# Optimization experiments

Hardware: AMD Instinct MI355X
Metric: run time of the kernel (lower is better)

## Reference

```python
import jax, jax.numpy as jnp
from jax import lax
import numpy as np

D_MODEL = 2048
BATCH = 4
SEQ = 4096
DEPTH = 4

PLE_DIM = 256
D_FF = 4 * D_MODEL
EPS = 1e-6
NEG = -1e30
FORCE_BONUS = 1e6

LRU_WIDTH = D_MODEL // 2
LRU_HEADS = 16
LRU_HEAD_DIM = LRU_WIDTH // LRU_HEADS
CONV_WIDTH = 4
LRU_C = 8.0
POOL_WIDTH = D_MODEL // 2
POOL_WINDOWS = (2, 4, 8, 16)
POOL_GROUPS = len(POOL_WINDOWS)
POOL_GROUP_DIM = POOL_WIDTH // POOL_GROUPS
AB_IN = 2 * LRU_WIDTH + POOL_WIDTH
AB_MIX = LRU_WIDTH + POOL_WIDTH

N_HEADS = 16
HEAD_DIM = D_MODEL // N_HEADS
N_KV = 4
HPG = N_HEADS // N_KV
KV_WIDTH = N_KV * HEAD_DIM
CMP_LEN = 32
CMP_STRIDE = 16
CMP_HIDDEN = 512
SEL_LEN = 64
SEL_TOPN = 16
WINDOW = 512
N_BRANCH = 3
Q_BLOCK = 32
C_MIX = N_HEADS * HEAD_DIM
C_IN = C_MIX + 6 * KV_WIDTH + N_BRANCH * N_HEADS

N_EVEN = (DEPTH + 1) // 2
N_ODD = DEPTH // 2


def rmsnorm(x, g):
    xf = x.astype(jnp.float32)
    y = xf * lax.rsqrt(jnp.mean(xf * xf, axis=-1, keepdims=True) + EPS)
    return (y * g.astype(jnp.float32)).astype(x.dtype)


def alibi_slopes():
    h = jnp.arange(1, N_HEADS + 1, dtype=jnp.float32)
    return jnp.exp2(-8.0 * h / N_HEADS).reshape(N_KV, HPG)


def causal_conv(x, w, b):
    S = x.shape[1]
    xp = jnp.pad(x, ((0, 0), (CONV_WIDTH - 1, 0), (0, 0)))
    out = b
    for k in range(CONV_WIDTH):
        out = out + xp[:, k:k + S] * w[k]
    return out


def _lin_combine(c1, c2):
    a1, b1 = c1
    a2, b2 = c2
    return a1 * a2, a2 * b1 + b2


def rg_lru(x, w_r, b_r, w_i, b_i, lam):
    B, S, W = x.shape
    xf = x.astype(jnp.float32)
    xh = xf.reshape(B, S, LRU_HEADS, LRU_HEAD_DIM)
    r = jax.nn.sigmoid(jnp.einsum('bshi,hij->bshj', xh, w_r.astype(jnp.float32)).reshape(B, S, W) + b_r.astype(jnp.float32))
    i = jax.nn.sigmoid(jnp.einsum('bshi,hij->bshj', xh, w_i.astype(jnp.float32)).reshape(B, S, W) + b_i.astype(jnp.float32))
    log_a = -LRU_C * r * jax.nn.softplus(-lam.astype(jnp.float32))
    a = jnp.exp(log_a)
    bvals = jnp.sqrt(-jnp.expm1(2.0 * log_a)) * (i * xf)
    _, h = lax.associative_scan(_lin_combine, (a, bvals), axis=1)
    return h.astype(x.dtype)


def pool_mixer(u, w, scale):
    B, S, _ = u.shape
    ug = u.astype(jnp.float32).reshape(B, S, POOL_GROUPS, POOL_GROUP_DIM)
    cs = jnp.cumsum(ug, axis=1)
    t = jnp.arange(S)
    outs = []
    for g, win in enumerate(POOL_WINDOWS):
        c = cs[:, :, g]
        prev = jnp.pad(c, ((0, 0), (win, 0), (0, 0)))[:, :S]
        cnt = jnp.minimum(t + 1, win).astype(jnp.float32)[None, :, None]
        outs.append((c - prev) / cnt - ug[:, :, g])
    d = jnp.stack(outs, axis=2)
    y = jnp.einsum('bsgi,gij->bsgj', d, w.astype(jnp.float32)).reshape(B, S, POOL_WIDTH)
    return (y * scale.astype(jnp.float32)).astype(u.dtype)


def ab_mixer(hn, w_in, conv_w, conv_b, w_r, b_r, w_i, b_i, lam, pool_w, pool_scale, w_out):
    z = hn @ w_in
    xr, gate, u = jnp.split(z, [LRU_WIDTH, 2 * LRU_WIDTH], axis=-1)
    xr = causal_conv(xr, conv_w, conv_b)
    y_lru = rg_lru(xr, w_r, b_r, w_i, b_i, lam) * jax.nn.gelu(gate)
    y_pool = pool_mixer(u, pool_w, pool_scale)
    return jnp.concatenate([y_lru, y_pool], axis=-1) @ w_out


def compress(kv, pos, w1, w2):
    S = kv.shape[1]
    n_cmp = (S - CMP_LEN) // CMP_STRIDE + 1
    idx = jnp.arange(n_cmp)[:, None] * CMP_STRIDE + jnp.arange(CMP_LEN)[None, :]
    blocks = kv[:, idx] + pos[None, None, :, None, :]
    hid = jax.nn.gelu(jnp.einsum('bnlgd,ldf->bngf', blocks, w1))
    return jnp.einsum('bngf,fd->bngd', hid, w2)


def nsa_mixer(hn, w_in, pos_k, w1_k, w2_k, pos_v, w1_v, w2_v, w_out):
    B, S, _ = hn.shape
    z = hn @ w_in
    splits = np.cumsum([C_MIX] + [KV_WIDTH] * 6).tolist()
    q, kc, vc, ks, vs, kw, vw, gl = jnp.split(z, splits, axis=-1)
    q = q.reshape(B, S, N_KV, HPG, HEAD_DIM) * (HEAD_DIM ** -0.5)
    kv_shape = (B, S, N_KV, HEAD_DIM)
    kc, vc, ks, vs, kw, vw = [a.reshape(kv_shape) for a in (kc, vc, ks, vs, kw, vw)]
    gates = jax.nn.sigmoid(gl.astype(jnp.float32)).reshape(B, S, N_BRANCH, N_KV, HPG)

    k_cmp = compress(kc, pos_k, w1_k, w2_k).astype(jnp.float32)
    v_cmp = compress(vc, pos_v, w1_v, w2_v).astype(jnp.float32)
    n_cmp = k_cmp.shape[1]
    n_sel = S // SEL_LEN
    top_n = min(SEL_TOPN, n_sel)
    cmp_start = jnp.arange(n_cmp) * CMP_STRIDE
    cmp_end = cmp_start + CMP_LEN - 1
    sel_start = jnp.arange(n_sel) * SEL_LEN
    ov = ((cmp_start[:, None] < sel_start[None, :] + SEL_LEN) & (cmp_start[:, None] + CMP_LEN > sel_start[None, :])).astype(jnp.float32)
    ks_blocks = ks.reshape(B, n_sel, SEL_LEN, N_KV, HEAD_DIM).transpose(0, 3, 1, 2, 4)
    vs_blocks = vs.reshape(B, n_sel, SEL_LEN, N_KV, HEAD_DIM).transpose(0, 3, 1, 2, 4)
    kw_pad = jnp.pad(kw, ((0, 0), (WINDOW, 0), (0, 0), (0, 0)))
    vw_pad = jnp.pad(vw, ((0, 0), (WINDOW, 0), (0, 0), (0, 0)))
    slopes = alibi_slopes()
    n_qblk = S // Q_BLOCK
    q_blocks = q.reshape(B, n_qblk, Q_BLOCK, N_KV, HPG, HEAD_DIM).swapaxes(0, 1)
    g_blocks = gates.reshape(B, n_qblk, Q_BLOCK, N_BRANCH, N_KV, HPG).swapaxes(0, 1)
    bi = jnp.arange(B)[:, None, None, None]
    gi = jnp.arange(N_KV)[None, :, None, None]
    jj = jnp.arange(n_sel)

    def one_block(args):
        blk, qb, gb = args
        t0 = blk * Q_BLOCK
        t = t0 + jnp.arange(Q_BLOCK)
        qf = qb.astype(jnp.float32)
        dist_c = (t[:, None] - cmp_end[None, :]).astype(jnp.float32)
        valid_c = dist_c >= 0
        s_c = jnp.einsum('bqghd,bngd->bghqn', qf, k_cmp) - slopes[None, :, :, None, None] * dist_c
        s_c = jnp.where(valid_c, s_c, NEG)
        p_c = jnp.where(valid_c, jax.nn.softmax(s_c, axis=-1), 0.0)
        o_c = jnp.einsum('bghqn,bngd->bqghd', p_c, v_cmp)
        imp = jnp.einsum('bghqn,nm->bgqm', p_c, ov)
        cur = t // SEL_LEN
        forced = (jj[None, :] == 0) | (jj[None, :] == cur[:, None]) | (jj[None, :] == cur[:, None] - 1)
        causal_s = sel_start[None, :] <= t[:, None]
        imp = jnp.where(forced, imp + FORCE_BONUS, imp)
        imp = jnp.where(causal_s, imp, NEG)
        _, idx = lax.top_k(imp, top_n)
        k_g = ks_blocks[bi, gi, idx].astype(jnp.float32)
        v_g = vs_blocks[bi, gi, idx].astype(jnp.float32)
        pos = idx[..., None] * SEL_LEN + jnp.arange(SEL_LEN)
        dist_s = (t[None, None, :, None, None] - pos).astype(jnp.float32)[:, :, None]
        s_s = jnp.einsum('bqghd,bgqnkd->bghqnk', qf, k_g) - slopes[None, :, :, None, None, None] * dist_s
        s_s = jnp.where(dist_s >= 0, s_s, NEG).reshape(B, N_KV, HPG, Q_BLOCK, top_n * SEL_LEN)
        p_s = jax.nn.softmax(s_s, axis=-1).reshape(B, N_KV, HPG, Q_BLOCK, top_n, SEL_LEN)
        o_s = jnp.einsum('bghqnk,bgqnkd->bqghd', p_s, v_g)
        kwb = lax.dynamic_slice_in_dim(kw_pad, t0, WINDOW + Q_BLOCK, axis=1).astype(jnp.float32)
        vwb = lax.dynamic_slice_in_dim(vw_pad, t0, WINDOW + Q_BLOCK, axis=1).astype(jnp.float32)
        s_pos = t0 - WINDOW + jnp.arange(WINDOW + Q_BLOCK)
        dist_w = t[:, None] - s_pos[None, :]
        valid_w = (dist_w >= 0) & (dist_w < WINDOW) & (s_pos[None, :] >= 0)
        s_w = jnp.einsum('bqghd,bkgd->bghqk', qf, kwb) - slopes[None, :, :, None, None] * dist_w.astype(jnp.float32)
        p_w = jax.nn.softmax(jnp.where(valid_w, s_w, NEG), axis=-1)
        o_w = jnp.einsum('bghqk,bkgd->bqghd', p_w, vwb)
        o = gb[:, :, 0, :, :, None] * o_c + gb[:, :, 1, :, :, None] * o_s + gb[:, :, 2, :, :, None] * o_w
        return o.astype(hn.dtype)

    o = lax.map(one_block, (jnp.arange(n_qblk), q_blocks, g_blocks))
    o = o.swapaxes(0, 1).reshape(B, S, C_MIX)
    return o @ w_out


def setup_inputs(seed: int = 0) -> dict:
    key = jax.random.key(seed)
    keys = iter(jax.random.split(key, 48))

    def nrm(shape, scale):
        return jax.random.normal(next(keys), shape, jnp.float32) * scale

    def gain(shape):
        return 1.0 + nrm(shape, 0.05)

    u = jax.random.uniform(next(keys), (N_EVEN, LRU_WIDTH), jnp.float32, 0.9, 0.999)
    s = u ** (1.0 / LRU_C)
    lam = jnp.log(s) - jnp.log1p(-s)
    return {
        'x': nrm((BATCH, SEQ, D_MODEL), 1.0),
        'p': nrm((DEPTH, BATCH, SEQ, PLE_DIM), 1.0),
        'ln_mix_g': gain((DEPTH, D_MODEL)),
        'ab_w_in': nrm((N_EVEN, D_MODEL, AB_IN), D_MODEL ** -0.5),
        'ab_conv_w': nrm((N_EVEN, CONV_WIDTH, LRU_WIDTH), CONV_WIDTH ** -0.5),
        'ab_conv_b': nrm((N_EVEN, LRU_WIDTH), 0.01),
        'ab_w_rgate': nrm((N_EVEN, LRU_HEADS, LRU_HEAD_DIM, LRU_HEAD_DIM), LRU_HEAD_DIM ** -0.5),
        'ab_b_rgate': nrm((N_EVEN, LRU_WIDTH), 0.1),
        'ab_w_igate': nrm((N_EVEN, LRU_HEADS, LRU_HEAD_DIM, LRU_HEAD_DIM), LRU_HEAD_DIM ** -0.5),
        'ab_b_igate': nrm((N_EVEN, LRU_WIDTH), 0.1),
        'ab_lambda': lam,
        'ab_pool_w': nrm((N_EVEN, POOL_GROUPS, POOL_GROUP_DIM, POOL_GROUP_DIM), POOL_GROUP_DIM ** -0.5),
        'ab_pool_scale': gain((N_EVEN, POOL_WIDTH)),
        'ab_w_out': nrm((N_EVEN, AB_MIX, D_MODEL), AB_MIX ** -0.5),
        'c_w_in': nrm((N_ODD, D_MODEL, C_IN), D_MODEL ** -0.5),
        'c_cmp_pos_k': nrm((N_ODD, CMP_LEN, HEAD_DIM), 0.02),
        'c_cmp_w1_k': nrm((N_ODD, CMP_LEN, HEAD_DIM, CMP_HIDDEN), (CMP_LEN * HEAD_DIM) ** -0.5),
        'c_cmp_w2_k': nrm((N_ODD, CMP_HIDDEN, HEAD_DIM), CMP_HIDDEN ** -0.5),
        'c_cmp_pos_v': nrm((N_ODD, CMP_LEN, HEAD_DIM), 0.02),
        'c_cmp_w1_v': nrm((N_ODD, CMP_LEN, HEAD_DIM, CMP_HIDDEN), (CMP_LEN * HEAD_DIM) ** -0.5),
        'c_cmp_w2_v': nrm((N_ODD, CMP_HIDDEN, HEAD_DIM), CMP_HIDDEN ** -0.5),
        'c_w_out': nrm((N_ODD, C_MIX, D_MODEL), C_MIX ** -0.5),
        'ln_mlp_g': gain((DEPTH, D_MODEL)),
        'mlp_w_up': nrm((DEPTH, D_MODEL, D_FF), D_MODEL ** -0.5),
# ... rest of the reference not shown
```

## Files before the change

kernel.hip:

```cpp
#include <hip/hip_runtime.h>
#include <hip/hip_cooperative_groups.h>
#include <cstdio>
namespace cg = cooperative_groups;

#ifndef REP_ATTN
#define REP_ATTN 1
#endif
#ifndef REP_LRU
#define REP_LRU 1
#endif
#ifndef REP_P0
#define REP_P0 1
#endif
#ifndef REP_UP
#define REP_UP 1
#endif
#ifndef MK_ONE_LAUNCH
#define MK_ONE_LAUNCH 1
#endif

#define LAS __attribute__((address_space(3)))
typedef unsigned short bf16_t;
typedef short bf16x8 __attribute__((ext_vector_type(8)));
typedef float f32x4 __attribute__((ext_vector_type(4)));
typedef float f32x2 __attribute__((ext_vector_type(2)));
typedef unsigned u32x4 __attribute__((ext_vector_type(4)));
typedef unsigned u32x2 __attribute__((ext_vector_type(2)));

constexpr int T_TOK = 16384, DM = 2048, SEQ = 4096, NB = 4, DFF = 8192, PLE = 256;
constexpr int AB_IN = 3072, C_IN = 5168, C_INP = 5376;
constexpr float EPSV = 1e-6f;
constexpr float LOG2E = 1.4426950408889634f;

__device__ __forceinline__ unsigned f2bf(float f) { unsigned u = __builtin_bit_cast(unsigned, f); return (u + 0x7fffu + ((u >> 16) & 1u)) >> 16; }
__device__ __forceinline__ unsigned pk2(float lo, float hi) { unsigned r; asm volatile("v_cvt_pk_bf16_f32 %0, %1, %2" : "=v"(r) : "v"(lo), "v"(hi)); return r; }
__device__ __forceinline__ float bf2f(unsigned short b) { return __builtin_bit_cast(float, ((unsigned)b) << 16); }
__device__ __forceinline__ float bflo(unsigned w) { return __builtin_bit_cast(float, w << 16); }
__device__ __forceinline__ float bfhi(unsigned w) { return __builtin_bit_cast(float, w & 0xffff0000u); }
__device__ __forceinline__ float shx(float v, int lane, int o) { return __builtin_bit_cast(float, __builtin_amdgcn_ds_bpermute((lane ^ o) << 2, __builtin_bit_cast(int, v))); }
__device__ __forceinline__ float wave_sum(float v, int lane) {
#pragma unroll
    for (int o = 1; o < 64; o <<= 1) v += shx(v, lane, o);
    return v;
}
__device__ __forceinline__ float sigmoidf_(float x) { return 1.0f / (1.0f + __expf(-x)); }
__device__ __forceinline__ float gelu_tanh(float x) {
    const float u = 0.7978845608028654f * (x + 0.044715f * x * x * x);
    const float e = __expf(2.0f * u);
    const float th = 1.0f - 2.0f / (e + 1.0f);
    return 0.5f * x * (1.0f + th);
}

__device__ __forceinline__ unsigned char* opqp(unsigned char* p) { size_t z = 0; asm volatile("" : "+s"(z)); return p + z; }
__device__ __forceinline__ int opq(int v) { asm volatile("" : "+s"(v)); return v; }
__device__ __forceinline__ int opaque_tid() { int t = threadIdx.x; asm volatile("" : "+v"(t)); return t; }
namespace pg8 {
constexpr int BM = 256, BK = 64, HALF = 128, HTB = HALF * BK * 2, STAGE_BYTES = 8 * HTB, NXCD = 8, WGM = 8;
__host__ __device__ __forceinline__ int lds_byte(int r, int c) { const int st = (r >> 4) * 2 + (c >> 5), rr = r & 15, cc = c & 31, ob = rr * 64 + cc * 2; return st * 1024 + (ob ^ (((ob >> 9) & 1) << 5)); }
__host__ __device__ __forceinline__ void stage_rc(int b, int& R, int& C) { const int st = b / 1024, sb = b % 1024, swz = sb ^ (((sb >> 9) & 1) << 5); R = (st >> 1) * 16 + swz / 64; C = (st & 1) * 32 + (swz % 64) / 2; }
__host__ __device__ __forceinline__ int perm32(int rho) { const int n = rho >> 4, i = rho & 15; return 8 * (i >> 2) + 4 * n + (i & 3); }

struct Unit { int pm, pn; };
struct Gemm { const bf16_t* A; const bf16_t* Bt; int M, N, K, lda, ldb; };
// ... 227 lines not shown
#pragma unroll
                    for (int q = 0; q < 4; ++q) { const size_t o2 = (size_t)rown * ldc + col0 + (q >> 1) * HALF + (q & 1) * 16; bc[q] = *(const f32x4*)(base + o2); if (MODE == 1) pc[q] = *(const f32x4*)(pp + o2); } }
                asm volatile("" ::: "memory"); }
            float ss = 0.f;
#pragma unroll
            for (int q = 0; q < 4; ++q) { const size_t o2 = off + (q >> 1) * HALF + (q & 1) * 16; const f32x4 a = av[q];
                *(f32x4*)(out + o2) = a;
                if (MODE != 2) { ss += (a[0] * a[0] + a[1] * a[1]) + (a[2] * a[2] + a[3] * a[3]); u32x2 w; w.x = pk2(a[0], a[1]); w.y = pk2(a[2], a[3]); *(u32x2*)(hb + o2) = w; } }
            if (MODE != 2) { ss += shx(ss, lane, 16); ss += shx(ss, lane, 32); if (fq == 0) rss_out[(size_t)row * 32 + u.pn * 4 + wc] = ss; }
        }
    }
};
struct EpiNsa {
    static constexpr bool PERM = true;
    bf16_t *Q, *KC, *VC, *KS, *VST, *KW, *VWT; float* GL; const float* rss;
    __device__ __forceinline__ void operator()(const f32x4 (&acc)[2][2][4][2], const Unit& u, int wr, int wc, int fr, int fq) const {
        const int row0 = u.pm * BM + wr * 64 + fr; const int pn = u.pn;
        float rsv[2][4];
#pragma unroll
        for (int ai = 0; ai < 2; ++ai)
#pragma unroll
            for (int m = 0; m < 4; ++m) rsv[ai][m] = row_rstd(rss, row0 + ai * HALF + m * 16, fq, fq * 16 + fr);
        asm volatile("" ::: "memory");
#pragma unroll
        for (int ai = 0; ai < 2; ++ai)
#pragma unroll
            for (int m = 0; m < 4; ++m) { const int row = row0 + ai * HALF + m * 16; const int b = row >> 12, s = row & 4095;
                const float rs = rsv[ai][m];
#pragma unroll
                for (int bj = 0; bj < 2; ++bj) { const f32x4 v0 = acc[ai][bj][m][0] * rs, v1 = acc[ai][bj][m][1] * rs;
                    const int cl = bj * HALF + wc * 32 + 8 * fq;
                    if (pn < 8) { u32x4 w; w.x = pk2(v0[0], v0[1]); w.y = pk2(v0[2], v0[3]); w.z = pk2(v1[0], v1[1]); w.w = pk2(v1[2], v1[3]);
                        *(u32x4*)(Q + (size_t)row * 2048 + pn * 256 + cl) = w; }
                    else if (pn < 20) { const int k = (pn - 8) >> 1; const int c = ((pn - 8) & 1) * 256 + cl; const int g = c >> 7, d = c & 127;
                        if (k == 3 || k == 5) { bf16_t* dst = (k == 3 ? VST : VWT) + ((size_t)((b * 4 + g) * 128 + d)) * 4096 + s;
#pragma unroll
                            for (int j = 0; j < 4; ++j) { dst[(size_t)j * 4096] = (bf16_t)f2bf(v0[j]); dst[(size_t)(4 + j) * 4096] = (bf16_t)f2bf(v1[j]); } }
                        else { bf16_t* dst = (k == 0 ? KC : k == 1 ? VC : k == 2 ? KS : KW) + ((size_t)((b * 4 + g) * 4096 + s)) * 128 + d;
                            u32x4 w; w.x = pk2(v0[0], v0[1]); w.y = pk2(v0[2], v0[3]); w.z = pk2(v1[0], v1[1]); w.w = pk2(v1[2], v1[3]);
                            *(u32x4*)dst = w; } }
                    else { if (cl < 48) { float* dst = GL + (size_t)row * 48 + cl;
                            f32x4 a, c2;
#pragma unroll
                            for (int j = 0; j < 4; ++j) { a[j] = sigmoidf_(v0[j]); c2[j] = sigmoidf_(v1[j]); }
                            *(f32x4*)dst = a; *(f32x4*)(dst + 4) = c2; } } } }
    }
};
template <int TR> struct EpiCmp2 {
    static constexpr bool PERM = true;
    bf16_t* O;
    __device__ __forceinline__ void operator()(const f32x4 (&acc)[2][2][4][2], const Unit& u, int wr, int wc, int fr, int fq) const {
        const int row0 = u.pm * BM + wr * 64 + fr; const int cl = wc * 32 + 8 * fq;
#pragma unroll
        for (int ai = 0; ai < 2; ++ai)
#pragma unroll
            for (int m = 0; m < 4; ++m) { const int row = row0 + ai * HALF + m * 16; const f32x4 v0 = acc[ai][0][m][0], v1 = acc[ai][0][m][1];
                if (TR == 0) { u32x4 w; w.x = pk2(v0[0], v0[1]); w.y = pk2(v0[2], v0[3]); w.z = pk2(v1[0], v1[1]); w.w = pk2(v1[2], v1[3]);
                    *(u32x4*)(O + (size_t)row * 128 + cl) = w; }
                else { bf16_t* dst = O + ((size_t)((row >> 8) * 128 + cl)) * 256 + (row & 255);
#pragma unroll
                    for (int j = 0; j < 4; ++j) { dst[(size_t)j * 256] = (bf16_t)f2bf(v0[j]); dst[(size_t)(4 + j) * 256] = (bf16_t)f2bf(v1[j]); } } }
    }
};

constexpr size_t al256(size_t x) { return (x + 255) & ~(size_t)255; }
constexpr size_t SZ_WIN = (size_t)AB_IN * DM * 2, SZ_SQ = (size_t)DM * DM * 2, SZ_CIN = (size_t)C_INP * DM * 2, SZ_W1 = (size_t)512 * 4096 * 2, SZ_W2 = (size_t)256 * 512 * 2;
constexpr size_t SZ_UP = (size_t)DFF * DM * 2, SZ_WP = (size_t)DM * PLE * 2, SZ_WRI = (size_t)16 * 64 * 64 * 2, SZ_POOLT = (size_t)4 * 256 * 256 * 2, SZ_WU = (size_t)DM * 1024 * 2;
constexpr size_t WS_WIN = 0;
constexpr size_t WS_WOUT = WS_WIN + 2 * SZ_WIN;
constexpr size_t WS_CIN = WS_WOUT + 2 * SZ_SQ;
constexpr size_t WS_COUT = WS_CIN + 2 * SZ_CIN;
constexpr size_t WS_W1K = WS_COUT + 2 * SZ_SQ;
constexpr size_t WS_W1V = WS_W1K + 2 * SZ_W1;
constexpr size_t WS_W2K = WS_W1V + 2 * SZ_W1;
constexpr size_t WS_W2V = WS_W2K + 2 * SZ_W2;
constexpr size_t WS_WUP = WS_W2V + 2 * SZ_W2;
constexpr size_t WS_WDN = WS_WUP + 4 * SZ_UP;
constexpr size_t WS_WG = WS_WDN + 4 * SZ_UP;
constexpr size_t WS_WP = WS_WG + 4 * SZ_SQ;
constexpr size_t WS_WR = WS_WP + 4 * SZ_WP;
constexpr size_t WS_WI = WS_WR + 2 * SZ_WRI;
constexpr size_t WS_POOLT = WS_WI + 2 * SZ_WRI;
constexpr size_t WS_WU = WS_POOLT + 2 * SZ_POOLT;
constexpr size_t WS_PB = WS_WU + 2 * SZ_WU;
constexpr size_t WS_POSB = WS_PB + (size_t)4 * T_TOK * PLE * 2;
constexpr size_t WS_XN = WS_POSB + 8192;
constexpr size_t WS_YB = WS_XN + (size_t)T_TOK * DM * 2;
constexpr size_t WS_Z = WS_YB + (size_t)T_TOK * DM * 2;
constexpr size_t SZ_KV = (size_t)16 * 4096 * 128 * 2;
constexpr size_t Z_Q = 0, Z_KC = (size_t)T_TOK * DM * 2, Z_VC = Z_KC + SZ_KV, Z_KS = Z_VC + SZ_KV, Z_VST = Z_KS + SZ_KV, Z_KW = Z_VST + SZ_KV, Z_VWT = Z_KW + SZ_KV;
constexpr size_t Z_GL = Z_VWT + SZ_KV, Z_HIDK = Z_GL + (size_t)T_TOK * 48 * 4, Z_HIDV = Z_HIDK + (size_t)4096 * 512 * 2, Z_KCMP = Z_HIDV + (size_t)4096 * 512 * 2, Z_VCMPT = Z_KCMP + (size_t)4096 * 128 * 2;
constexpr size_t WS_BAR = WS_Z + (size_t)T_TOK * DFF * 2;
constexpr size_t WS_ROWSS = WS_BAR + XCD_BAR_WORDS * 4 + 256;
constexpr size_t WS_PP = WS_ROWSS + (size_t)13 * T_TOK * 32 * 4;
constexpr size_t WS_END = WS_PP + (size_t)T_TOK * DM * 4;
static_assert(Z_VCMPT + 4096 * 128 * 2 <= (size_t)T_TOK * DFF * 2, "z region");
static_assert(WS_END <= (size_t)1 << 30, "workspace");
constexpr int LDS_BYTES = 147456;

struct Args { const float* in[29]; float* out; unsigned char* ws; int lo, hi, one, pad; };

__device__ __forceinline__ void titem_load(float (&v)[32], const float* W, int N, int ldw, int item, int lane) {
    const int nblk = (N + 31) / 32, kb = item / nblk, nb = item % nblk, k0 = 64 * kb, n0 = 32 * nb;
    const int nn = n0 + (lane & 31); const bool ok = nn < N;
    const float* p = W + (size_t)(k0 + (lane >> 5)) * ldw + nn;
#pragma unroll
    for (int i = 0; i < 32; ++i) v[i] = ok ? p[(size_t)(2 * i) * ldw] : 0.f;
}
__device__ __forceinline__ void titem_store(const float (&v)[32], int N, bf16_t* WT, int ldt, LAS float* scr, int item, int lane, const float* gk) {
    const int nblk = (N + 31) / 32, kb = item / nblk, nb = item % nblk, k0 = 64 * kb, n0 = 32 * nb;
#pragma unroll
    for (int i = 0; i < 32; ++i) scr[(2 * i + (lane >> 5)) * 33 + (lane & 31)] = v[i];
    asm volatile("s_waitcnt lgkmcnt(0)" ::: "memory");
    const int c = lane & 7;
    f32x4 g0 = (f32x4){1.f, 1.f, 1.f, 1.f}, g1 = g0; if (gk) { g0 = *(const f32x4*)(gk + k0 + 8 * c); g1 = *(const f32x4*)(gk + k0 + 8 * c + 4); }
#pragma unroll
    for (int j = 0; j < 4; ++j) { const int n = (lane >> 3) + 8 * j; const LAS float* s = scr + (8 * c) * 33 + n;
        u32x4 o; o.x = pk2(s[0 * 33] * g0[0], s[1 * 33] * g0[1]); o.y = pk2(s[2 * 33] * g0[2], s[3 * 33] * g0[3]); o.z = pk2(s[4 * 33] * g1[0], s[5 * 33] * g1[1]); o.w = pk2(s[6 * 33] * g1[2], s[7 * 33] * g1[3]);
        if (n0 + n < N) *(u32x4*)(WT + (size_t)(n0 + n) * ldt + k0 + 8 * c) = o; }
    asm volatile("s_waitcnt lgkmcnt(0)" ::: "memory");
}
__device__ __forceinline__ void conv_mat(const float* W, int K, int N, int ldw, bf16_t* WT, int ldt, LAS float* scr, int gw, int NGW, int lane, int& rot, const float* gk = nullptr) {
    const int nitems = (K / 64) * ((N + 31) / 32);
    int it = gw - rot; if (it < 0) it += NGW;
    rot = (rot + nitems) % NGW;
    if (it >= nitems) return;
    float va[32], vb[32];
    titem_load(va, W, N, ldw, it, lane);
    for (;;) {
        const int n1 = it + NGW; if (n1 < nitems) titem_load(vb, W, N, ldw, n1, lane);
        titem_store(va, N, WT, ldt, scr, it, lane, gk);
        if (n1 >= nitems) break;
        const int n2 = n1 + NGW; if (n2 < nitems) titem_load(va, W, N, ldw, n2, lane);
        titem_store(vb, N, WT, ldt, scr, n1, lane, gk);
        if (n2 >= nitems) break;
        it = n2;
    }
}
__device__ __forceinline__ void conv_plain(const float* src, int rows, int ncols, int lds_, bf16_t* dst, int ldd, int gt, int NGT, const float* gk = nullptr) {
    const int cpr = ncols / 8; const long total = (long)rows * cpr;
    for (long i = gt; i < total; i += NGT) { const int r = (int)(i / cpr), c = (int)(i % cpr) * 8;
        f32x4 a = *(const f32x4*)(src + (size_t)r * lds_ + c), b = *(const f32x4*)(src + (size_t)r * lds_ + c + 4);
        if (gk) { const float gg = gk[r]; a = a * gg; b = b * gg; }
        u32x4 o; o.x = f2bf(a[0]) | (f2bf(a[1]) << 16); o.y = f2bf(a[2]) | (f2bf(a[3]) << 16); o.z = f2bf(b[0]) | (f2bf(b[1]) << 16); o.w = f2bf(b[2]) | (f2bf(b[3]) << 16);
        *(u32x4*)(dst + (size_t)r * ldd + c) = o; }
}
__device__ __forceinline__ void zero_fill16(unsigned char* p, size_t bytes, int gt, int NGT) {
    const u32x4 z = (u32x4){0u, 0u, 0u, 0u};
    for (size_t i = (size_t)gt * 16; i < bytes; i += (size_t)NGT * 16) *(u32x4*)(p + i) = z;
}

template <bool F32OUT>
__device__ __forceinline__ void rmsnorm_rows(const float* X, const float* g, bf16_t* O, float* OF, int bx, int NGW) {
    asm volatile("" ::: "memory"); const int tid = opaque_tid(), lane = tid & 63; const int gw = opq(bx) * 8 + __builtin_amdgcn_readfirstlane(tid >> 6);
    f32x4 gv[8];
#pragma unroll
    for (int j = 0; j < 8; ++j) gv[j] = *(const f32x4*)(g + (lane + 64 * j) * 4);
    for (int r = gw; r < T_TOK; r += NGW) {
        const float* xr = X + (size_t)r * DM; f32x4 v[8]; float s = 0.f;
#pragma unroll
// ... 323 lines not shown
    }
#pragma unroll
    for (int ci = 0; ci < 2; ++ci) { float lt = l[ci]; lt += shx(lt, lane, 16); lt += shx(lt, lane, 32); const float gwv = GL[((size_t)(b * SEQ + tpos[ci])) * 48 + 32 + head]; const float sc = lt > 0.f ? gwv / lt : 0.f;
        bf16_t* op = YB + ((size_t)(b * SEQ + tpos[ci])) * DM + head * 128 + fq * 4;
#pragma unroll
        for (int dt = 0; dt < 8; ++dt) { const f32x4 o = O[ci][dt] * sc; const u32x2 pv = *(const u32x2*)(op + dt * 16); u32x2 w; w.x = pk2(bflo(pv.x) + o[0], bfhi(pv.x) + o[1]); w.y = pk2(bflo(pv.y) + o[2], bfhi(pv.y) + o[3]); *(u32x2*)(op + dt * 16) = w; } }
}

__global__ void __launch_bounds__(512) fwd_kernel(Args a) {
    extern __shared__ __attribute__((aligned(16))) unsigned char lds_raw[];
    LAS unsigned char* lds = (LAS unsigned char*)lds_raw;
    const int G = gridDim.x, bx = blockIdx.x;
    const int NGW = G * 8, NGT = G * 512;
#define GW() (opq(bx) * 8 + __builtin_amdgcn_readfirstlane(opaque_tid() >> 6))
    unsigned char* ws = a.ws;
    int ph = 0;
    { volatile LAS unsigned* MISC = (volatile LAS unsigned*)(lds + LDS_BYTES - 64); if (threadIdx.x < 16) MISC[threadIdx.x] = 0u; }
    __syncthreads();
    (void)xcd_barrier_post((unsigned*)(ws + WS_BAR), (volatile LAS unsigned*)(lds + LDS_BYTES - 64));
#ifndef ONLY
#define ONLY -1
#endif
#define EN(id) (ONLY < 0 || ONLY == (id))
#define ON() (ph >= a.lo && ph < a.hi)
#define SEAM() do { ++ph; if (a.one) { if (ph == 1) cg::this_grid().sync(); else { XcdBarrier bar; bar.bar = (unsigned*)(opqp(ws) + WS_BAR); bar.x = xb_xcc_id(); bar.st = (volatile LAS unsigned*)(lds + LDS_BYTES - 64); xcd_barrier(bar); } } } while (0)

    bf16_t* XN = (bf16_t*)(ws + WS_XN); bf16_t* YB = (bf16_t*)(ws + WS_YB); unsigned char* Z = ws + WS_Z;
    float* posb = (float*)(ws + WS_POSB);

    if (EN(0) && ON())
#pragma unroll 1
    for (int rp0 = 0; rp0 < REP_P0; ++rp0) {
        const int tid = opaque_tid(), lane = tid & 63, wave = __builtin_amdgcn_readfirstlane(tid >> 6), gw = bx * 8 + wave, gt = bx * 512 + tid;
        LAS float* scr = (LAS float*)(lds + wave * 8448);
        int rot = 0;
        for (int i = 0; i < 4; ++i) {
            conv_mat(a.in[23] + (size_t)i * DM * DFF, DM, DFF, DFF, (bf16_t*)(ws + WS_WUP + i * SZ_UP), DM, scr, gw, NGW, lane, rot, a.in[22] + i * DM);
            conv_mat(a.in[24] + (size_t)i * DFF * DM, DFF, DM, DM, (bf16_t*)(ws + WS_WDN + i * SZ_UP), DFF, scr, gw, NGW, lane, rot);
            conv_mat(a.in[26] + (size_t)i * DM * DM, DM, DM, DM, (bf16_t*)(ws + WS_WG + i * SZ_SQ), DM, scr, gw, NGW, lane, rot, a.in[25] + i * DM);
            conv_mat(a.in[27] + (size_t)i * PLE * DM, PLE, DM, DM, (bf16_t*)(ws + WS_WP + i * SZ_WP), PLE, scr, gw, NGW, lane, rot);
        }
        for (int j = 0; j < 2; ++j) {
            conv_mat(a.in[3] + (size_t)j * DM * AB_IN, DM, 2048, AB_IN, (bf16_t*)(ws + WS_WIN + j * SZ_WIN), DM, scr, gw, NGW, lane, rot, a.in[2] + (2 * j) * DM);
            conv_mat(a.in[13] + (size_t)j * DM * DM, DM, DM, DM, (bf16_t*)(ws + WS_WOUT + j * SZ_SQ), DM, scr, gw, NGW, lane, rot);
            conv_mat(a.in[14] + (size_t)j * DM * C_IN, DM, C_IN, C_IN, (bf16_t*)(ws + WS_CIN + j * SZ_CIN), DM, scr, gw, NGW, lane, rot, a.in[2] + (2 * j + 1) * DM);
            conv_mat(a.in[21] + (size_t)j * DM * DM, DM, DM, DM, (bf16_t*)(ws + WS_COUT + j * SZ_SQ), DM, scr, gw, NGW, lane, rot);
            conv_mat(a.in[16] + (size_t)j * 4096 * 512, 4096, 512, 512, (bf16_t*)(ws + WS_W1K + j * SZ_W1), 4096, scr, gw, NGW, lane, rot);
            conv_mat(a.in[19] + (size_t)j * 4096 * 512, 4096, 512, 512, (bf16_t*)(ws + WS_W1V + j * SZ_W1), 4096, scr, gw, NGW, lane, rot);
            conv_mat(a.in[17] + (size_t)j * 512 * 128, 512, 128, 128, (bf16_t*)(ws + WS_W2K + j * SZ_W2), 512, scr, gw, NGW, lane, rot);
            conv_mat(a.in[20] + (size_t)j * 512 * 128, 512, 128, 128, (bf16_t*)(ws + WS_W2V + j * SZ_W2), 512, scr, gw, NGW, lane, rot);
            for (int h = 0; h < 16; ++h) {
                conv_mat(a.in[6] + ((size_t)j * 16 + h) * 4096, 64, 64, 64, (bf16_t*)(ws + WS_WR + j * SZ_WRI) + h * 4096, 64, scr, gw, NGW, lane, rot);
                conv_mat(a.in[8] + ((size_t)j * 16 + h) * 4096, 64, 64, 64, (bf16_t*)(ws + WS_WI + j * SZ_WRI) + h * 4096, 64, scr, gw, NGW, lane, rot);
            }
            for (int gI = 0; gI < 4; ++gI)
                conv_mat(a.in[11] + ((size_t)j * 4 + gI) * 65536, 256, 256, 256, (bf16_t*)(ws + WS_POOLT + j * SZ_POOLT) + gI * 65536, 256, scr, gw, NGW, lane, rot);
            conv_plain(a.in[3] + (size_t)j * DM * AB_IN + 2048, DM, 1024, AB_IN, (bf16_t*)(ws + WS_WU + j * SZ_WU), 1024, gt, NGT, a.in[2] + (2 * j) * DM);
            zero_fill16(ws + WS_CIN + j * SZ_CIN + (size_t)C_IN * DM * 2, (size_t)(C_INP - C_IN) * DM * 2, gt, NGT);
            zero_fill16(ws + WS_W2K + j * SZ_W2 + (size_t)128 * 512 * 2, (size_t)128 * 512 * 2, gt, NGT);
            zero_fill16(ws + WS_W2V + j * SZ_W2 + (size_t)128 * 512 * 2, (size_t)128 * 512 * 2, gt, NGT);
        }
        conv_plain(a.in[1], 4 * T_TOK, PLE, PLE, (bf16_t*)(ws + WS_PB), PLE, gt, NGT);
        rows_to_bf16_ss(a.in[0], XN, (float*)(ws + WS_ROWSS), bx, NGW);
        __syncthreads();
        for (int it = gw; it < 4 * 8; it += NGW) { const int q = it >> 3, fc = it & 7, j = q >> 1;
            const float* pos = a.in[(q & 1) ? 18 : 15] + (size_t)j * 4096; const float* w1 = a.in[(q & 1) ? 19 : 16] + (size_t)j * 4096 * 512 + fc * 64 + lane;
            float acc0 = 0.f, acc1 = 0.f, acc2 = 0.f, acc3 = 0.f;
            for (int k = 0; k < 4096; k += 4) { acc0 += pos[k] * w1[(size_t)k * 512]; acc1 += pos[k + 1] * w1[(size_t)(k + 1) * 512]; acc2 += pos[k + 2] * w1[(size_t)(k + 2) * 512]; acc3 += pos[k + 3] * w1[(size_t)(k + 3) * 512]; }
            posb[q * 512 + fc * 64 + lane] = (acc0 + acc1) + (acc2 + acc3); }
    }
    SEAM();
    if (EN(1) && ON()) {
        if (bx < 64) { const int j = bx >> 5, gI = (bx >> 3) & 3, pn = bx & 7;
            pg8::Gemm gm{(const bf16_t*)(ws + WS_POOLT + j * SZ_POOLT) + gI * 65536, (const bf16_t*)(ws + WS_WU + j * SZ_WU) + gI * 256, 256, 2048, 256, 256, 1024};
            pg8::StaticOrder S; S.init(256, 2048, G, pn);
            EpiBf16<0> E{(bf16_t*)(ws + WS_WIN + j * SZ_WIN) + (size_t)(2048 + gI * 256) * DM, DM, nullptr, nullptr};
            pg8::gemm_phase(lds, gm, S, E); }
    }
    SEAM();
#pragma unroll 1
    for (int layer = 0; layer < 4; ++layer) {
        const int j = layer >> 1; const bool even = (layer & 1) == 0;
        unsigned char* wsl = opqp(ws); unsigned char* Zl = wsl + WS_Z; bf16_t* XNl = (bf16_t*)(wsl + WS_XN); bf16_t* YBl = (bf16_t*)(wsl + WS_YB); float* posbl = (float*)(wsl + WS_POSB);
        const float* hin = (layer == 0) ? a.in[0] : a.out;
        float* RSS = (float*)(wsl + WS_ROWSS); float* PPl = (float*)(wsl + WS_PP);
        const bf16_t* Ain = (layer == 0) ? XNl : YBl;
        if (EN(3) && ON()) {
            if (even) { pg8::Gemm gm{Ain, (const bf16_t*)(wsl + WS_WIN + j * SZ_WIN), T_TOK, AB_IN, DM, DM, DM};
                pg8::StaticOrder S; S.init(T_TOK, AB_IN, opq(G), opq(bx)); EpiBf16<0> E{(bf16_t*)Zl, AB_IN, nullptr, RSS + (size_t)(layer * 3) * T_TOK * 32}; pg8::gemm_phase(lds, gm, S, E); }
            else { pg8::Gemm gm{Ain, (const bf16_t*)(wsl + WS_CIN + j * SZ_CIN), T_TOK, C_INP, DM, DM, DM};
                pg8::StaticOrder S; S.init(T_TOK, C_INP, opq(G), opq(bx));
                EpiNsa E{(bf16_t*)(Zl + Z_Q), (bf16_t*)(Zl + Z_KC), (bf16_t*)(Zl + Z_VC), (bf16_t*)(Zl + Z_KS), (bf16_t*)(Zl + Z_VST), (bf16_t*)(Zl + Z_KW), (bf16_t*)(Zl + Z_VWT), (float*)(Zl + Z_GL), RSS + (size_t)(layer * 3) * T_TOK * 32};
                pg8::gemm_phase(lds, gm, S, E); }
        }
        SEAM();
        if (even) {
            if (EN(4) && ON()) {
#ifndef NO_LRU
#pragma unroll 1
                for (int rp = 0; rp < REP_LRU; ++rp)
                for (int it = opq(bx); it < 256; it += G)
                    lru_item(lds, it, (const bf16_t*)Zl, a.in[4] + (size_t)j * 4096, a.in[5] + j * 1024, (const bf16_t*)(wsl + WS_WR + j * SZ_WRI), (const bf16_t*)(wsl + WS_WI + j * SZ_WRI),
                             a.in[7] + j * 1024, a.in[9] + j * 1024, a.in[10] + j * 1024, YBl);
#endif
                for (int it = opq(bx); it < 256; it += G) pool_item(it, (const bf16_t*)Zl, a.in[12] + j * 1024, YBl);
            }
            SEAM();
        } else {
            if (EN(5) && ON()) {
                if (bx < 64) { const int kv = bx >> 5;
                    pg8::Gemm gm{(const bf16_t*)(Zl + (kv ? Z_VC : Z_KC)), (const bf16_t*)(wsl + (kv ? WS_W1V : WS_W1K) + j * SZ_W1), 4096, 512, 4096, 2048, 4096};
                    pg8::StaticOrder S; S.init(4096, 512, opq(G), opq(bx) & 31);
                    EpiBf16<2> E{(bf16_t*)(Zl + (kv ? Z_HIDV : Z_HIDK)), 512, posbl + (j * 2 + kv) * 512, nullptr}; pg8::gemm_phase(lds, gm, S, E); }
            }
            SEAM();
            if (EN(6) && ON()) {
                if (bx < 16) { pg8::Gemm gm{(const bf16_t*)(Zl + Z_HIDK), (const bf16_t*)(wsl + WS_W2K + j * SZ_W2), 4096, 256, 512, 512, 512};
                    pg8::StaticOrder S; S.init(4096, 256, opq(G), opq(bx)); EpiCmp2<0> E{(bf16_t*)(Zl + Z_KCMP)}; pg8::gemm_phase(lds, gm, S, E); }
                else if (bx < 32) { pg8::Gemm gm{(const bf16_t*)(Zl + Z_HIDV), (const bf16_t*)(wsl + WS_W2V + j * SZ_W2), 4096, 256, 512, 512, 512};
                    pg8::StaticOrder S; S.init(4096, 256, opq(G), opq(bx) - 16); EpiCmp2<1> E{(bf16_t*)(Zl + Z_VCMPT)}; pg8::gemm_phase(lds, gm, S, E); }
            }
            SEAM();
            if (EN(7) && ON()) {
#pragma unroll 1
                for (int rp = 0; rp < REP_ATTN; ++rp)
                for (int it = opq(bx), r = 0; it < 1024; it += G, ++r) { const int c = it % 256, rr = it / 256; const int cp = (rr & 1) ? 255 - c : c;
                    const int tq = 63 - (rr * 16 + (cp >> 4)), bgi = cp & 15;
#ifndef NO_ATTN
                    nsa_item(lds, bgi >> 2, bgi & 3, tq, (const bf16_t*)(Zl + Z_Q), (const bf16_t*)(Zl + Z_KS), (const bf16_t*)(Zl + Z_VST), (const bf16_t*)(Zl + Z_KW), (const bf16_t*)(Zl + Z_VWT),
                             (const bf16_t*)(Zl + Z_KCMP), (const bf16_t*)(Zl + Z_VCMPT), (const float*)(Zl + Z_GL), YBl);
#endif
                }
                __syncthreads();
            }
            SEAM();
        }
        if (EN(8) && ON()) { pg8::Gemm gm{YBl, (const bf16_t*)(wsl + (even ? WS_WOUT : WS_COUT) + j * SZ_SQ), T_TOK, DM, DM, DM, DM};
            pg8::StaticOrder S; S.init(T_TOK, DM, opq(G), opq(bx)); EpiF32<0> E{hin, a.out, nullptr, DM, XNl, RSS + (size_t)(layer * 3 + 1) * T_TOK * 32, nullptr}; pg8::gemm_phase(lds, gm, S, E);
            { pg8::Gemm gp{(const bf16_t*)(wsl + WS_PB) + (size_t)layer * T_TOK * PLE, (const bf16_t*)(wsl + WS_WP + layer * SZ_WP), T_TOK, DM, PLE, PLE, PLE};
              pg8::StaticOrder S2; S2.init(T_TOK, DM, opq(G), opq(bx)); EpiF32<2> E2{nullptr, PPl, nullptr, DM, nullptr, nullptr, nullptr}; pg8::gemm_phase(lds, gp, S2, E2); } }
        SEAM();
        if (EN(10) && ON())
#pragma unroll 1
        for (int rpu = 0; rpu < REP_UP; ++rpu) { pg8::Gemm gm{XNl, (const bf16_t*)(wsl + WS_WUP + layer * SZ_UP), T_TOK, DFF, DM, DM, DM};
            pg8::StaticOrder S; S.init(T_TOK, DFF, opq(G), opq(bx)); EpiBf16<1> E{(bf16_t*)Zl, DFF, nullptr, RSS + (size_t)(layer * 3 + 1) * T_TOK * 32}; pg8::gemm_phase(lds, gm, S, E); }
        SEAM();
// ... 40 lines not shown
```

Before: 9.008 ms.

## Split NSA gate columns into separate GEMM overlapped with compression, widen weight transpose tiles

The odd-layer input projection is trimmed from 5376 to 5120 padded columns. The 48 gate columns move into a separate 256-wide GEMM that runs on otherwise idle blocks during the compression-MLP phase. Weight conversion tiles grow from 64x32 to 64x64 per wave, which doubles the LDS scratch and register footprint. The position-bias matvec is split into many k-chunks that are reduced in a later phase, instead of 32 long serial dot products. The aim is to cut padded GEMM work and balance load across phases, at the cost of extra partial-sum buffers and more register pressure in the transpose.

Result: faster. 8.768 ms (-2.7%).

```diff
diff --git a/kernel.hip b/kernel.hip
--- a/kernel.hip
+++ b/kernel.hip
@@ -28,7 +28,7 @@
 typedef unsigned u32x2 __attribute__((ext_vector_type(2)));
 
 constexpr int T_TOK = 16384, DM = 2048, SEQ = 4096, NB = 4, DFF = 8192, PLE = 256;
-constexpr int AB_IN = 3072, C_IN = 5168, C_INP = 5376;
+constexpr int AB_IN = 3072, C_IN = 5168, C_INP = 5120;
 constexpr float EPSV = 1e-6f;
 constexpr float LOG2E = 1.4426950408889634f;
 
@@ -322,18 +322,35 @@
                     const int cl = bj * HALF + wc * 32 + 8 * fq;
                     if (pn < 8) { u32x4 w; w.x = pk2(v0[0], v0[1]); w.y = pk2(v0[2], v0[3]); w.z = pk2(v1[0], v1[1]); w.w = pk2(v1[2], v1[3]);
                         *(u32x4*)(Q + (size_t)row * 2048 + pn * 256 + cl) = w; }
-                    else if (pn < 20) { const int k = (pn - 8) >> 1; const int c = ((pn - 8) & 1) * 256 + cl; const int g = c >> 7, d = c & 127;
+                    else { const int k = (pn - 8) >> 1; const int c = ((pn - 8) & 1) * 256 + cl; const int g = c >> 7, d = c & 127;
                         if (k == 3 || k == 5) { bf16_t* dst = (k == 3 ? VST : VWT) + ((size_t)((b * 4 + g) * 128 + d)) * 4096 + s;
 #pragma unroll
                             for (int j = 0; j < 4; ++j) { dst[(size_t)j * 4096] = (bf16_t)f2bf(v0[j]); dst[(size_t)(4 + j) * 4096] = (bf16_t)f2bf(v1[j]); } }
                         else { bf16_t* dst = (k == 0 ? KC : k == 1 ? VC : k == 2 ? KS : KW) + ((size_t)((b * 4 + g) * 4096 + s)) * 128 + d;
                             u32x4 w; w.x = pk2(v0[0], v0[1]); w.y = pk2(v0[2], v0[3]); w.z = pk2(v1[0], v1[1]); w.w = pk2(v1[2], v1[3]);
                             *(u32x4*)dst = w; } }
-                    else { if (cl < 48) { float* dst = GL + (size_t)row * 48 + cl;
-                            f32x4 a, c2;
-#pragma unroll
-                            for (int j = 0; j < 4; ++j) { a[j] = sigmoidf_(v0[j]); c2[j] = sigmoidf_(v1[j]); }
-                            *(f32x4*)dst = a; *(f32x4*)(dst + 4) = c2; } } } }
+ } }
+    }
+};
+struct EpiGates {
+    static constexpr bool PERM = true;
+    float* GL; const float* rss;
+    __device__ __forceinline__ void operator()(const f32x4 (&acc)[2][2][4][2], const Unit& u, int wr, int wc, int fr, int fq) const {
+        const int row0 = u.pm * BM + wr * 64 + fr; const int cl = wc * 32 + 8 * fq;
+        float rsv[2][4];
+#pragma unroll
+        for (int ai = 0; ai < 2; ++ai)
+#pragma unroll
+            for (int m = 0; m < 4; ++m) rsv[ai][m] = row_rstd(rss, row0 + ai * HALF + m * 16, fq, fq * 16 + fr);
+        if (cl < 48) {
+#pragma unroll
+            for (int ai = 0; ai < 2; ++ai)
+#pragma unroll
+                for (int m = 0; m < 4; ++m) { const int row = row0 + ai * HALF + m * 16; const float rs = rsv[ai][m];
+                    const f32x4 v0 = acc[ai][0][m][0] * rs, v1 = acc[ai][0][m][1] * rs; f32x4 a, c2;
+#pragma unroll
+                    for (int j = 0; j < 4; ++j) { a[j] = sigmoidf_(v0[j]); c2[j] = sigmoidf_(v1[j]); }
+                    float* dst = GL + (size_t)row * 48 + cl; *(f32x4*)dst = a; *(f32x4*)(dst + 4) = c2; } }
     }
 };
 template <int TR> struct EpiCmp2 {
@@ -383,39 +400,41 @@
 constexpr size_t WS_BAR = WS_Z + (size_t)T_TOK * DFF * 2;
 constexpr size_t WS_ROWSS = WS_BAR + XCD_BAR_WORDS * 4 + 256;
 constexpr size_t WS_PP = WS_ROWSS + (size_t)13 * T_TOK * 32 * 4;
-constexpr size_t WS_END = WS_PP + (size_t)T_TOK * DM * 4;
+constexpr size_t WS_POSP = WS_PP + (size_t)T_TOK * DM * 4;
+constexpr size_t WS_WGL = WS_POSP + (size_t)4 * 64 * 512 * 4;
+constexpr size_t WS_END = WS_WGL + (size_t)2 * 256 * DM * 2;
 static_assert(Z_VCMPT + 4096 * 128 * 2 <= (size_t)T_TOK * DFF * 2, "z region");
 static_assert(WS_END <= (size_t)1 << 30, "workspace");
 constexpr int LDS_BYTES = 147456;
 
 struct Args { const float* in[29]; float* out; unsigned char* ws; int lo, hi, one, pad; };
 
-__device__ __forceinline__ void titem_load(float (&v)[32], const float* W, int N, int ldw, int item, int lane) {
-    const int nblk = (N + 31) / 32, kb = item / nblk, nb = item % nblk, k0 = 64 * kb, n0 = 32 * nb;
-    const int nn = n0 + (lane & 31); const bool ok = nn < N;
-    const float* p = W + (size_t)(k0 + (lane >> 5)) * ldw + nn;
-#pragma unroll
-    for (int i = 0; i < 32; ++i) v[i] = ok ? p[(size_t)(2 * i) * ldw] : 0.f;
-}
-__device__ __forceinline__ void titem_store(const float (&v)[32], int N, bf16_t* WT, int ldt, LAS float* scr, int item, int lane, const float* gk) {
-    const int nblk = (N + 31) / 32, kb = item / nblk, nb = item % nblk, k0 = 64 * kb, n0 = 32 * nb;
-#pragma unroll
-    for (int i = 0; i < 32; ++i) scr[(2 * i + (lane >> 5)) * 33 + (lane & 31)] = v[i];
+__device__ __forceinline__ void titem_load(float (&v)[64], const float* W, int N, int ldw, int item, int lane) {
+    const int nblk = (N + 63) / 64, kb = item / nblk, nb = item % nblk, k0 = 64 * kb, n0 = 64 * nb;
+    const int nn = n0 + lane; const bool ok = nn < N;
+    const float* p = W + (size_t)k0 * ldw + nn;
+#pragma unroll
+    for (int i = 0; i < 64; ++i) v[i] = ok ? p[(size_t)i * ldw] : 0.f;
+}
+__device__ __forceinline__ void titem_store(const float (&v)[64], int N, bf16_t* WT, int ldt, LAS float* scr, int item, int lane, const float* gk) {
+    const int nblk = (N + 63) / 64, kb = item / nblk, nb = item % nblk, k0 = 64 * kb, n0 = 64 * nb;
+#pragma unroll
+    for (int i = 0; i < 64; ++i) scr[i * 65 + lane] = v[i];
     asm volatile("s_waitcnt lgkmcnt(0)" ::: "memory");
     const int c = lane & 7;
     f32x4 g0 = (f32x4){1.f, 1.f, 1.f, 1.f}, g1 = g0; if (gk) { g0 = *(const f32x4*)(gk + k0 + 8 * c); g1 = *(const f32x4*)(gk + k0 + 8 * c + 4); }
 #pragma unroll
-    for (int j = 0; j < 4; ++j) { const int n = (lane >> 3) + 8 * j; const LAS float* s = scr + (8 * c) * 33 + n;
-        u32x4 o; o.x = pk2(s[0 * 33] * g0[0], s[1 * 33] * g0[1]); o.y = pk2(s[2 * 33] * g0[2], s[3 * 33] * g0[3]); o.z = pk2(s[4 * 33] * g1[0], s[5 * 33] * g1[1]); o.w = pk2(s[6 * 33] * g1[2], s[7 * 33] * g1[3]);
+    for (int j = 0; j < 8; ++j) { const int n = (lane >> 3) + 8 * j; const LAS float* s = scr + (8 * c) * 65 + n;
+        u32x4 o; o.x = pk2(s[0 * 65] * g0[0], s[1 * 65] * g0[1]); o.y = pk2(s[2 * 65] * g0[2], s[3 * 65] * g0[3]); o.z = pk2(s[4 * 65] * g1[0], s[5 * 65] * g1[1]); o.w = pk2(s[6 * 65] * g1[2], s[7 * 65] * g1[3]);
         if (n0 + n < N) *(u32x4*)(WT + (size_t)(n0 + n) * ldt + k0 + 8 * c) = o; }
     asm volatile("s_waitcnt lgkmcnt(0)" ::: "memory");
 }
 __device__ __forceinline__ void conv_mat(const float* W, int K, int N, int ldw, bf16_t* WT, int ldt, LAS float* scr, int gw, int NGW, int lane, int& rot, const float* gk = nullptr) {
-    const int nitems = (K / 64) * ((N + 31) / 32);
+    const int nitems = (K / 64) * ((N + 63) / 64);
     int it = gw - rot; if (it < 0) it += NGW;
     rot = (rot + nitems) % NGW;
     if (it >= nitems) return;
-    float va[32], vb[32];
+    float va[64], vb[64];
     titem_load(va, W, N, ldw, it, lane);
     for (;;) {
         const int n1 = it + NGW; if (n1 < nitems) titem_load(vb, W, N, ldw, n1, lane);
@@ -805,7 +824,7 @@
 #pragma unroll 1
     for (int rp0 = 0; rp0 < REP_P0; ++rp0) {
         const int tid = opaque_tid(), lane = tid & 63, wave = __builtin_amdgcn_readfirstlane(tid >> 6), gw = bx * 8 + wave, gt = bx * 512 + tid;
-        LAS float* scr = (LAS float*)(lds + wave * 8448);
+        LAS float* scr = (LAS float*)(lds + wave * 16640);
         int rot = 0;
         for (int i = 0; i < 4; ++i) {
             conv_mat(a.in[23] + (size_t)i * DM * DFF, DM, DFF, DFF, (bf16_t*)(ws + WS_WUP + i * SZ_UP), DM, scr, gw, NGW, lane, rot, a.in[22] + i * DM);
@@ -816,7 +835,8 @@
         for (int j = 0; j < 2; ++j) {
             conv_mat(a.in[3] + (size_t)j * DM * AB_IN, DM, 2048, AB_IN, (bf16_t*)(ws + WS_WIN + j * SZ_WIN), DM, scr, gw, NGW, lane, rot, a.in[2] + (2 * j) * DM);
             conv_mat(a.in[13] + (size_t)j * DM * DM, DM, DM, DM, (bf16_t*)(ws + WS_WOUT + j * SZ_SQ), DM, scr, gw, NGW, lane, rot);
-            conv_mat(a.in[14] + (size_t)j * DM * C_IN, DM, C_IN, C_IN, (bf16_t*)(ws + WS_CIN + j * SZ_CIN), DM, scr, gw, NGW, lane, rot, a.in[2] + (2 * j + 1) * DM);
+            conv_mat(a.in[14] + (size_t)j * DM * C_IN, DM, C_INP, C_IN, (bf16_t*)(ws + WS_CIN + j * SZ_CIN), DM, scr, gw, NGW, lane, rot, a.in[2] + (2 * j + 1) * DM);
+            conv_mat(a.in[14] + (size_t)j * DM * C_IN + C_INP, DM, 48, C_IN, (bf16_t*)(ws + WS_WGL + (size_t)j * 256 * DM * 2), DM, scr, gw, NGW, lane, rot, a.in[2] + (2 * j + 1) * DM);
             conv_mat(a.in[21] + (size_t)j * DM * DM, DM, DM, DM, (bf16_t*)(ws + WS_COUT + j * SZ_SQ), DM, scr, gw, NGW, lane, rot);
             conv_mat(a.in[16] + (size_t)j * 4096 * 512, 4096, 512, 512, (bf16_t*)(ws + WS_W1K + j * SZ_W1), 4096, scr, gw, NGW, lane, rot);
             conv_mat(a.in[19] + (size_t)j * 4096 * 512, 4096, 512, 512, (bf16_t*)(ws + WS_W1V + j * SZ_W1), 4096, scr, gw, NGW, lane, rot);
@@ -829,18 +849,18 @@
             for (int gI = 0; gI < 4; ++gI)
                 conv_mat(a.in[11] + ((size_t)j * 4 + gI) * 65536, 256, 256, 256, (bf16_t*)(ws + WS_POOLT + j * SZ_POOLT) + gI * 65536, 256, scr, gw, NGW, lane, rot);
             conv_plain(a.in[3] + (size_t)j * DM * AB_IN + 2048, DM, 1024, AB_IN, (bf16_t*)(ws + WS_WU + j * SZ_WU), 1024, gt, NGT, a.in[2] + (2 * j) * DM);
-            zero_fill16(ws + WS_CIN + j * SZ_CIN + (size_t)C_IN * DM * 2, (size_t)(C_INP - C_IN) * DM * 2, gt, NGT);
+            zero_fill16(ws + WS_WGL + (size_t)j * 256 * DM * 2 + (size_t)48 * DM * 2, (size_t)208 * DM * 2, gt, NGT);
             zero_fill16(ws + WS_W2K + j * SZ_W2 + (size_t)128 * 512 * 2, (size_t)128 * 512 * 2, gt, NGT);
             zero_fill16(ws + WS_W2V + j * SZ_W2 + (size_t)128 * 512 * 2, (size_t)128 * 512 * 2, gt, NGT);
         }
         conv_plain(a.in[1], 4 * T_TOK, PLE, PLE, (bf16_t*)(ws + WS_PB), PLE, gt, NGT);
         rows_to_bf16_ss(a.in[0], XN, (float*)(ws + WS_ROWSS), bx, NGW);
-        __syncthreads();
-        for (int it = gw; it < 4 * 8; it += NGW) { const int q = it >> 3, fc = it & 7, j = q >> 1;
-            const float* pos = a.in[(q & 1) ? 18 : 15] + (size_t)j * 4096; const float* w1 = a.in[(q & 1) ? 19 : 16] + (size_t)j * 4096 * 512 + fc * 64 + lane;
+        for (int it = gw; it < 4 * 8 * 64; it += NGW) { const int q = it >> 9, fc = (it >> 6) & 7, kc = it & 63, j = q >> 1;
+            const float* pos = a.in[(q & 1) ? 18 : 15] + (size_t)j * 4096 + kc * 64; const float* w1 = a.in[(q & 1) ? 19 : 16] + (size_t)j * 4096 * 512 + (size_t)kc * 64 * 512 + fc * 64 + lane;
             float acc0 = 0.f, acc1 = 0.f, acc2 = 0.f, acc3 = 0.f;
-            for (int k = 0; k < 4096; k += 4) { acc0 += pos[k] * w1[(size_t)k * 512]; acc1 += pos[k + 1] * w1[(size_t)(k + 1) * 512]; acc2 += pos[k + 2] * w1[(size_t)(k + 2) * 512]; acc3 += pos[k + 3] * w1[(size_t)(k + 3) * 512]; }
-            posb[q * 512 + fc * 64 + lane] = (acc0 + acc1) + (acc2 + acc3); }
+#pragma unroll 4
+            for (int k = 0; k < 64; k += 4) { acc0 += pos[k] * w1[(size_t)k * 512]; acc1 += pos[k + 1] * w1[(size_t)(k + 1) * 512]; acc2 += pos[k + 2] * w1[(size_t)(k + 2) * 512]; acc3 += pos[k + 3] * w1[(size_t)(k + 3) * 512]; }
+            ((float*)(ws + WS_POSP))[((size_t)q * 64 + kc) * 512 + fc * 64 + lane] = (acc0 + acc1) + (acc2 + acc3); }
     }
     SEAM();
     if (EN(1) && ON()) {
@@ -849,6 +869,10 @@
             pg8::StaticOrder S; S.init(256, 2048, G, pn);
             EpiBf16<0> E{(bf16_t*)(ws + WS_WIN + j * SZ_WIN) + (size_t)(2048 + gI * 256) * DM, DM, nullptr, nullptr};
             pg8::gemm_phase(lds, gm, S, E); }
+        else { const int tid = opaque_tid(); const float* pp = (const float*)(ws + WS_POSP);
+            for (int o = (bx - 64) * 512 + tid; o < 2048; o += (G - 64) * 512) { const int q = o >> 9, f = o & 511; float acc = 0.f;
+                for (int kc = 0; kc < 64; ++kc) acc += pp[((size_t)q * 64 + kc) * 512 + f];
+                posb[o] = acc; } }
     }
     SEAM();
 #pragma unroll 1
@@ -885,6 +909,8 @@
                     pg8::Gemm gm{(const bf16_t*)(Zl + (kv ? Z_VC : Z_KC)), (const bf16_t*)(wsl + (kv ? WS_W1V : WS_W1K) + j * SZ_W1), 4096, 512, 4096, 2048, 4096};
                     pg8::StaticOrder S; S.init(4096, 512, opq(G), opq(bx) & 31);
                     EpiBf16<2> E{(bf16_t*)(Zl + (kv ? Z_HIDV : Z_HIDK)), 512, posbl + (j * 2 + kv) * 512, nullptr}; pg8::gemm_phase(lds, gm, S, E); }
+                else if (bx < 128) { pg8::Gemm gm{Ain, (const bf16_t*)(wsl + WS_WGL + (size_t)j * 256 * DM * 2), T_TOK, 256, DM, DM, DM};
+                    pg8::StaticOrder S; S.init(T_TOK, 256, opq(G), opq(bx) - 64); EpiGates E{(float*)(Zl + Z_GL), RSS + (size_t)(layer * 3) * T_TOK * 32}; pg8::gemm_phase(lds, gm, S, E); }
             }
             SEAM();
             if (EN(6) && ON()) {
```
